# Optimization experiments

Measured on AMD Instinct MI355X. Metric: run time of the kernel, lower is better.

Reference implementation:

```python
import math
import jax
import jax.numpy as jnp
from jax import lax

D_MODEL = 1024
BATCH = 2
SEQ = 8192
DEPTH = 2

GRID_W = 64
CTX_LEN = 256
EPS = 1e-6
F32 = jnp.float32

F_GROUPS = 4
F_GROUP_DIM = D_MODEL // 16
F_WIDTH = F_GROUPS * F_GROUP_DIM
DA_HEADS = 4
DA_QK_DIM = D_MODEL // 16
DA_V_DIM = 2 * DA_QK_DIM
DA_QK_WIDTH = DA_HEADS * 2 * DA_QK_DIM
DA_WIDTH = DA_HEADS * DA_V_DIM
ATT_SCALE = DA_QK_DIM ** -0.5
QBLOCK = 128
ROPE_BASE = 10000.0
CV_WIDTH = D_MODEL // 4
CONV_TAPS = 31
POOL_WINDOWS = (2, 4, 8, 16)
P_GROUP_DIM = D_MODEL // 16
P_WIDTH = len(POOL_WINDOWS) * P_GROUP_DIM
N_BRANCH = 4
D_FF = ((8 * D_MODEL // 3 + 127) // 128) * 128
FFN_TAPS = 3

OFF_F = 0
OFF_Q = OFF_F + F_WIDTH
OFF_K = OFF_Q + DA_QK_WIDTH
OFF_V = OFF_K + DA_QK_WIDTH
OFF_C = OFF_V + DA_WIDTH
OFF_P = OFF_C + 2 * CV_WIDTH
OFF_G = OFF_P + P_WIDTH
IN_WIDTH = OFF_G + N_BRANCH * D_MODEL


def rmsnorm(x, g):
    xf = x.astype(F32)
    y = xf * lax.rsqrt(jnp.mean(xf * xf, axis=-1, keepdims=True) + EPS)
    return (y * g.astype(F32)).astype(x.dtype)


def layernorm(x, g, b):
    xf = x.astype(F32)
    mu = jnp.mean(xf, axis=-1, keepdims=True)
    var = jnp.mean(jnp.square(xf - mu), axis=-1, keepdims=True)
    return ((xf - mu) * lax.rsqrt(var + EPS) * g.astype(F32) + b.astype(F32)).astype(x.dtype)


def dwconv(x, w, b):
    taps = w.shape[0]
    pad = (taps - 1) // 2
    y = lax.conv_general_dilated(x, w[:, None, :].astype(x.dtype), (1,), [(pad, taps - 1 - pad)],
                                 dimension_numbers=('NWC', 'WIO', 'NWC'),
                                 feature_group_count=x.shape[-1])
    return y + b


def axial_tables(rows, dtype):
    nf = DA_QK_DIM // 4
    inv = ROPE_BASE ** (-jnp.arange(nf, dtype=F32) / nf)
    r = jnp.repeat(jnp.arange(rows, dtype=F32), GRID_W)
    col = jnp.tile(jnp.arange(GRID_W, dtype=F32), rows)
    ar = r[:, None] * inv
    ac = col[:, None] * inv
    sh = (rows * GRID_W, 1, 1, nf)
    return (jnp.cos(ar).reshape(sh).astype(dtype), jnp.sin(ar).reshape(sh).astype(dtype),
            jnp.cos(ac).reshape(sh).astype(dtype), jnp.sin(ac).reshape(sh).astype(dtype))


def rot_half(x, cos, sin):
    m = x.shape[-1] // 2
    x1, x2 = x[..., :m], x[..., m:]
    return jnp.concatenate([x1 * cos - x2 * sin, x2 * cos + x1 * sin], axis=-1)


def axial_rope(x, rope):
    cos_r, sin_r, cos_c, sin_c = rope
    n = x.shape[-1] // 2
    return jnp.concatenate([rot_half(x[..., :n], cos_r, sin_r), rot_half(x[..., n:], cos_c, sin_c)], axis=-1)


def diff_attention(q, k, v, lam):
    b, lq = q.shape[0], q.shape[1]
    nb = lq // QBLOCK
    qb = (q * ATT_SCALE).reshape(b, nb, QBLOCK, DA_HEADS, 2, DA_QK_DIM).swapaxes(0, 1)

    def block(qi):
        s = jnp.einsum('bqhmd,bkhmd->bhmqk', qi, k).astype(F32)
        pr = jax.nn.softmax(s, axis=-1)
        w = pr[:, :, 0] - lam * pr[:, :, 1]
        return jnp.einsum('bhqk,bkhd->bqhd', w.astype(v.dtype), v)

    o = lax.map(block, qb)
    return o.swapaxes(0, 1).reshape(b, lq, DA_HEADS, DA_V_DIM)


def fourier_mix(u):
    b, l, _ = u.shape
    ug = u.astype(F32).reshape(b, l, F_GROUPS, F_GROUP_DIM)
    y = jnp.real(jnp.fft.fft2(ug, axes=(1, 3), norm='ortho'))
    return y.reshape(b, l, F_WIDTH).astype(u.dtype)


def conformer_conv(u, dw_w, dw_b, ln_g, ln_b):
    a, gt = jnp.split(u, 2, axis=-1)
    z = a * jax.nn.sigmoid(gt)
    z = dwconv(z, dw_w, dw_b)
    z = layernorm(z, ln_g, ln_b)
    return jax.nn.silu(z)


def multiscale_pool(u, pool_w, pool_scale):
    b, l, _ = u.shape
    uf = u.astype(F32)
    csum = jnp.concatenate([jnp.zeros((b, 1, P_WIDTH), F32), jnp.cumsum(uf, axis=1)], axis=1)
    t = jnp.arange(l)
    means = []
    for g, win in enumerate(POOL_WINDOWS):
        lo = jnp.clip(t - win // 2, 0, l - 1)
        hi = jnp.clip(t + win - win // 2 - 1, 0, l - 1)
        cs = csum[..., g * P_GROUP_DIM:(g + 1) * P_GROUP_DIM]
        cnt = (hi - lo + 1).astype(F32)[None, :, None]
        means.append((cs[:, hi + 1] - cs[:, lo]) / cnt)
    d = (jnp.concatenate(means, axis=-1) - uf).astype(u.dtype)
    d = d.reshape(b, l, len(POOL_WINDOWS), P_GROUP_DIM)
    y = jnp.einsum('blgc,gcd->blgd', d, pool_w).reshape(b, l, P_WIDTH)
    return y * pool_scale


def token_mixer(p, k_ctx, v_ctx, rope, lam, lam_init, subln_g, conv_dw_w, conv_dw_b, conv_ln_g, conv_ln_b,
                pool_w, pool_scale, wo_f, wo_a, wo_c, wo_p, w_out):
    b, l, _ = p.shape
    u_f = p[..., OFF_F:OFF_Q]
    q = p[..., OFF_Q:OFF_K].reshape(b, l, DA_HEADS, 2, DA_QK_DIM)
    k = p[..., OFF_K:OFF_V].reshape(b, l, DA_HEADS, 2, DA_QK_DIM)
    v = p[..., OFF_V:OFF_C].reshape(b, l, DA_HEADS, DA_V_DIM)
    u_c = p[..., OFF_C:OFF_P]
    u_p = p[..., OFF_P:OFF_G]
    gates = jax.nn.sigmoid(p[..., OFF_G:].astype(F32)).astype(p.dtype).reshape(b, l, N_BRANCH, D_MODEL)
    if rope is None:
        keys, vals = k, v
    else:
        q = axial_rope(q, rope)
        keys = jnp.concatenate([k_ctx, axial_rope(k, rope)], axis=1)
        vals = jnp.concatenate([v_ctx, v], axis=1)
    o_a = diff_attention(q, keys, vals, lam)
    o_a = (rmsnorm(o_a, subln_g) * (1.0 - lam_init)).reshape(b, l, DA_WIDTH)
    y = (gates[:, :, 0] * (fourier_mix(u_f) @ wo_f)
         + gates[:, :, 1] * (o_a @ wo_a)
         + gates[:, :, 2] * (conformer_conv(u_c, conv_dw_w, conv_dw_b, conv_ln_g, conv_ln_b) @ wo_c)
         + gates[:, :, 3] * (multiscale_pool(u_p, pool_w, pool_scale) @ wo_p))
    return y @ w_out


def conv_ffn(h, w_up, dw_w, dw_b, w_down):
    val, gt = jnp.split(h @ w_up, 2, axis=-1)
    gt = jax.nn.gelu(dwconv(gt, dw_w, dw_b), approximate=False)
    return (val * gt) @ w_down


def setup_inputs(seed: int = 0) -> dict:
    key = jax.random.key(seed)
    ks = jax.random.split(key, 30)

    def nrm(i, shape, s):
        return jax.random.normal(ks[i], shape, F32) * s

    L, D = DEPTH, D_MODEL
    return {
        "x": nrm(0, (BATCH, SEQ, D), 1.0),
        "c": nrm(1, (BATCH, D), 1.0),
        "ctx": nrm(2, (BATCH, CTX_LEN, D), 1.0),
        "c_ctx": nrm(3, (D,), 1.0),
        "norm1_g": 1.0 + nrm(4, (L, D), 0.02),
        "norm2_g": 1.0 + nrm(5, (L, D), 0.02),
        "ada_w": nrm(6, (L, D, 6 * D), 0.5 * D ** -0.5),
        "ada_b": nrm(7, (L, 6 * D), 0.02),
        "w_in": nrm(8, (L, D, IN_WIDTH), D ** -0.5),
        "lam_q1": nrm(9, (L, DA_QK_DIM), 0.1),
        "lam_k1": nrm(10, (L, DA_QK_DIM), 0.1),
        "lam_q2": nrm(11, (L, DA_QK_DIM), 0.1),
        "lam_k2": nrm(12, (L, DA_QK_DIM), 0.1),
        "subln_g": 1.0 + nrm(13, (L, DA_V_DIM), 0.02),
        "conv_dw_w": nrm(14, (L, CONV_TAPS, CV_WIDTH), CONV_TAPS ** -0.5),
        "conv_dw_b": nrm(15, (L, CV_WIDTH), 0.02),
        "conv_ln_g": 1.0 + nrm(16, (L, CV_WIDTH), 0.02),
        "conv_ln_b": nrm(17, (L, CV_WIDTH), 0.02),
        "pool_w": nrm(18, (L, len(POOL_WINDOWS), P_GROUP_DIM, P_GROUP_DIM), P_GROUP_DIM ** -0.5),
        "pool_scale": 1.0 + nrm(19, (L, P_WIDTH), 0.02),
        "wo_f": nrm(20, (L, F_WIDTH, D), F_WIDTH ** -0.5),
        "wo_a": nrm(21, (L, DA_WIDTH, D), DA_WIDTH ** -0.5),
        "wo_c": nrm(22, (L, CV_WIDTH, D), CV_WIDTH ** -0.5),
        "wo_p": nrm(23, (L, P_WIDTH, D), P_WIDTH ** -0.5),
        "w_out": nrm(24, (L, D, D), D ** -0.5),
        "w_up": nrm(25, (L, D, 2 * D_FF), D ** -0.5),
        "ffn_dw_w": nrm(26, (L, FFN_TAPS, D_FF), FFN_TAPS ** -0.5),
        "ffn_dw_b": nrm(27, (L, D_FF), 0.02),
        "w_down": nrm(28, (L, D_FF, D), D_FF ** -0.5),
        "final_g": 1.0 + nrm(29, (D,), 0.02),
    }


def reference(x, c, ctx, c_ctx, norm1_g, norm2_g, ada_w, ada_b, w_in, lam_q1, lam_k1, lam_q2, lam_k2,
              subln_g, conv_dw_w, conv_dw_b, conv_ln_g, conv_ln_b, pool_w, pool_scale, wo_f, wo_a, wo_c,
              wo_p, w_out, w_up, ffn_dw_w, ffn_dw_b, w_down, final_g):
    b = x.shape[0]
    n_ctx = ctx.shape[1]
    rows = x.shape[1] // GRID_W
    rope = axial_tables(rows, x.dtype)
    for l in range(DEPTH):
        last = l == DEPTH - 1
        lam_init = 0.8 - 0.6 * math.exp(-0.3 * l)
        lam = (jnp.exp(jnp.sum(lam_q1[l].astype(F32) * lam_k1[l].astype(F32)))
               - jnp.exp(jnp.sum(lam_q2[l].astype(F32) * lam_k2[l].astype(F32))) + lam_init)
        mod_x = (jax.nn.silu(c) @ ada_w[l] + ada_b[l])[:, None, :]
        mod_c = (jax.nn.silu(c_ctx) @ ada_w[l] + ada_b[l])[None, None, :]
        sh1, sc1, g1, sh2, sc2, g2 = jnp.split(mod_x, 6, axis=-1)
        csh1, csc1, cg1, csh2, csc2, cg2 = jnp.split(mod_c, 6, axis=-1)

        hc = rmsnorm(ctx, norm1_g[l]) * (1.0 + csc1) + csh1
        if last:
            kv_c = hc @ w_in[l][:, OFF_K:OFF_C]
        else:
            pc = hc @ w_in[l]
            kv_c = pc[..., OFF_K:OFF_C]
        k_c = kv_c[..., :DA_QK_WIDTH].reshape(b, n_ctx, DA_HEADS, 2, DA_QK_DIM)
        v_c = kv_c[..., DA_QK_WIDTH:].reshape(b, n_ctx, DA_HEADS, DA_V_DIM)

        hx = rmsnorm(x, norm1_g[l]) * (1.0 + sc1) + sh1
        x = x + g1 * token_mixer(hx @ w_in[l], k_c, v_c, rope, lam, lam_init, subln_g[l], conv_dw_w[l],
                                 conv_dw_b[l], conv_ln_g[l], conv_ln_b[l], pool_w[l], pool_scale[l],
                                 wo_f[l], wo_a[l], wo_c[l], wo_p[l], w_out[l])
        hx2 = rmsnorm(x, norm2_g[l]) * (1.0 + sc2) + sh2
        x = x + g2 * conv_ffn(hx2, w_up[l], ffn_dw_w[l], ffn_dw_b[l], w_down[l])

        if not last:
            ctx = ctx + cg1 * token_mixer(pc, None, None, None, lam, lam_init, subln_g[l], conv_dw_w[l],
                                          conv_dw_b[l], conv_ln_g[l], conv_ln_b[l], pool_w[l], pool_scale[l],
                                          wo_f[l], wo_a[l], wo_c[l], wo_p[l], w_out[l])
            hc2 = rmsnorm(ctx, norm2_g[l]) * (1.0 + csc2) + csh2
            ctx = ctx + cg2 * conv_ffn(hc2, w_up[l], ffn_dw_w[l], ffn_dw_b[l], w_down[l])
    return rmsnorm(x, final_g)
```

## Files before the change

### kernel.hip

```cpp
#include <hip/hip_runtime.h>
#include <cstdio>
#include <cstdint>

#define LAS __attribute__((address_space(3)))
#define GAS __attribute__((address_space(1)))
typedef unsigned short bf16_t;
typedef short bf16x8 __attribute__((ext_vector_type(8)));
typedef short s16x4 __attribute__((ext_vector_type(4)));
typedef float f32x2 __attribute__((ext_vector_type(2)));
typedef float f32x4 __attribute__((ext_vector_type(4)));
typedef float f32x16 __attribute__((ext_vector_type(16)));
typedef unsigned u32x2 __attribute__((ext_vector_type(2)));
typedef unsigned u32x4 __attribute__((ext_vector_type(4)));

#ifndef ATT_V
#define ATT_V 2
#endif
#ifndef MK_N_LAUNCHES
#define MK_N_LAUNCHES 1
#endif

constexpr int DM = 1024, SEQ = 8192, NBATCH = 2, CTXL = 256;
constexpr int ML = NBATCH * SEQ;
constexpr int MC = NBATCH * CTXL;
// ... 138 lines not shown
                        *(u32x2*)(ZG + (size_t)(R0 + rr) * 256 + (pn - 7) * 128 + bj * 64 + (cl >> 1)) = w; } }
        } else {
#pragma unroll
            for (int ai = 0; ai < 2; ++ai)
#pragma unroll
                for (int m = 0; m < 4; ++m) { const int rr = ai * 128 + m * 16 + rl;
#pragma unroll
                    for (int bj = 0; bj < 2; ++bj) { u32x2 w;
#pragma unroll
                        for (int n = 0; n < 2; ++n) { const f32x4 a = acc[ai][bj][m][n]; unsigned q = 0;
#pragma unroll
                            for (int j = 0; j < 4; ++j) { float s = sigm(a[j]) * 255.0f + 0.5f; s = s < 1.0f ? 1.0f : s; q |= ((unsigned)s) << (8 * j); }
                            if (n == 0) w.x = q; else w.y = q; }
                        *(u32x2*)(G + (size_t)(R0 + rr) * 4096 + (pn - 10) * 256 + bj * 128 + cl) = w; } }
        }
    }
};

struct EpiBf {
    static constexpr bool PERM = true, AFTER_DRAIN = false, RESCALE = false;
    bf16_t* O; int ldc;
    __device__ __forceinline__ void operator()(const f32x4 (&acc)[2][2][4][2], const Unit& u, int wr, int wc, int fr, int fq) const {
        const int row0 = u.pm * 256 + wr * 64 + fr, col0 = u.pn * 256 + wc * 32 + 8 * fq;
#pragma unroll
        for (int ai = 0; ai < 2; ++ai)
#pragma unroll
            for (int m = 0; m < 4; ++m)
#pragma unroll
                for (int bj = 0; bj < 2; ++bj) *(u32x4*)(O + (size_t)(row0 + ai * 128 + m * 16) * ldc + col0 + bj * 128) = pack8(acc[ai][bj][m][0], acc[ai][bj][m][1]);
    }
};

struct EpiRes {
    static constexpr bool PERM = false, AFTER_DRAIN = false, RESCALE = false;
    const float* base_lat; const float* base_ctx; float* out_lat; float* out_ctx; const float* mod; int goff;
    __device__ __forceinline__ void operator()(const f32x4 (&acc)[2][2][4][2], const Unit& u, int wr, int wc, int fr, int fq) const {
        const int pm = u.pm; const bool lat = pm < 64; const int mrow = lat ? (pm >> 5) : 2;
        const float* base = lat ? base_lat + (size_t)pm * 256 * 1024 : base_ctx + (size_t)(pm - 64) * 256 * 1024;
        float* out = lat ? out_lat + (size_t)pm * 256 * 1024 : out_ctx + (size_t)(pm - 64) * 256 * 1024;
        const int col0 = u.pn * 256 + wc * 32 + 4 * fq;
        f32x4 gv[2][2];
#pragma unroll
        for (int bj = 0; bj < 2; ++bj)
#pragma unroll
            for (int n = 0; n < 2; ++n) gv[bj][n] = *(const f32x4*)(mod + mrow * 6144 + goff + col0 + bj * 128 + n * 16);
#pragma unroll
        for (int ai = 0; ai < 2; ++ai)
#pragma unroll
            for (int m = 0; m < 4; ++m) { const size_t ro = (size_t)(ai * 128 + wr * 64 + m * 16 + fr) * 1024 + col0;
#pragma unroll
                for (int bj = 0; bj < 2; ++bj)
#pragma unroll
                    for (int n = 0; n < 2; ++n) { const size_t off = ro + bj * 128 + n * 16; const f32x4 b = *(const f32x4*)(base + off); *(f32x4*)(out + off) = b + gv[bj][n] * acc[ai][bj][m][n]; } }
    }
};

struct EpiVal {
    static constexpr bool PERM = true, AFTER_DRAIN = false, RESCALE = false;
    const bf16_t* GT; bf16_t* H; const float* dww; const float* dwb;
    __device__ __forceinline__ void operator()(const f32x4 (&acc)[2][2][4][2], const Unit& u, int wr, int wc, int fr, int fq) const {
        const int pm = u.pm; const bool lat = pm < 64; const int R0 = pm * 256, t0 = lat ? (R0 & 8191) : 0, L = lat ? 8192 : 256;
        const int rl = wr * 64 + fr;
#pragma unroll
        for (int bj = 0; bj < 2; ++bj) { const int col = u.pn * 256 + bj * 128 + wc * 32 + 8 * fq;
            f32x4 w0[2], w1[2], w2[2], bb[2];
#pragma unroll
            for (int n = 0; n < 2; ++n) { w0[n] = *(const f32x4*)(dww + col + 4 * n); w1[n] = *(const f32x4*)(dww + 2816 + col + 4 * n); w2[n] = *(const f32x4*)(dww + 5632 + col + 4 * n); bb[n] = *(const f32x4*)(dwb + col + 4 * n); }
#pragma unroll
            for (int ai = 0; ai < 2; ++ai) {
#pragma unroll
              for (int mh = 0; mh < 4; mh += 2) {
                u32x4 gm[4], g0[4], gq[4];
#pragma unroll
                for (int m = mh; m < mh + 2; ++m) { const int rr = ai * 128 + m * 16 + rl, t = t0 + rr; const bf16_t* gp = GT + (size_t)(R0 + rr) * 2816 + col;
                    gm[m] = (u32x4){0u, 0u, 0u, 0u}; gq[m] = (u32x4){0u, 0u, 0u, 0u}; g0[m] = *(const u32x4*)gp;
                    if (t > 0) gm[m] = *(const u32x4*)(gp - 2816);
                    if (t < L - 1) gq[m] = *(const u32x4*)(gp + 2816); }
                asm volatile("" ::: "memory");
#pragma unroll
                for (int m = mh; m < mh + 2; ++m) { const int rr = ai * 128 + m * 16 + rl;
                    f32x4 o[2];
#pragma unroll
                    for (int n = 0; n < 2; ++n) { f32x4 c;
#pragma unroll
                        for (int j = 0; j < 4; ++j) { const int e = 4 * n + j; const unsigned wm = gm[m][e >> 1], wz = g0[m][e >> 1], wp = gq[m][e >> 1];
                            const float xm = (e & 1) ? __uint_as_float(wm & 0xffff0000u) : __uint_as_float(wm << 16), xz = (e & 1) ? __uint_as_float(wz & 0xffff0000u) : __uint_as_float(wz << 16),
                                        xp = (e & 1) ? __uint_as_float(wp & 0xffff0000u) : __uint_as_float(wp << 16);
                            c[j] = w0[n][j] * xm + w1[n][j] * xz + w2[n][j] * xp + bb[n][j]; }
                        const f32x2 ga = gelu_pk((f32x2){c[0], c[1]}), gb = gelu_pk((f32x2){c[2], c[3]});
                        const f32x4 v = acc[ai][bj][m][n]; o[n] = (f32x4){v[0] * ga.x, v[1] * ga.y, v[2] * gb.x, v[3] * gb.y}; }
                    *(u32x4*)(H + (size_t)(R0 + rr) * 2816 + col) = pack8(o[0], o[1]); }
                asm volatile("" ::: "memory");
              }
            }
        }
    }
};

struct EpiBranch {
    static constexpr bool PERM = true, AFTER_DRAIN = false, RESCALE = true;
    const unsigned char* G; bf16_t* Y;
    __device__ __forceinline__ void rescale(f32x4 (&acc)[2][2][4][2], const Unit& u, int t, int wr, int wc, int fr, int fq) const {
        const int bp = (t == 4) ? 0 : (t == 12) ? 1 : 2;
        const __amdgpu_buffer_rsrc_t rs = __builtin_amdgcn_make_buffer_rsrc((void*)G, 0, MT * 4096, 0x00020000);
        const int voff = (u.pm * 256 + wr * 64 + fr) * 4096 + u.pn * 256 + wc * 32 + 8 * fq;
#pragma unroll
        for (int ai = 0; ai < 2; ++ai)
#pragma unroll
            for (int m = 0; m < 4; ++m) {
#pragma unroll
                for (int bj = 0; bj < 2; ++bj) { const int so = (ai * 128 + m * 16) * 4096 + bj * 128 + bp * 1024;
                    const u32x2 p = __builtin_bit_cast(u32x2, __builtin_amdgcn_raw_buffer_load_b64(rs, voff, so, 0)), q = __builtin_bit_cast(u32x2, __builtin_amdgcn_raw_buffer_load_b64(rs, voff, so + 1024, 0));
#pragma unroll
                    for (int n = 0; n < 2; ++n) { const unsigned pw = n ? p.y : p.x, qw = n ? q.y : q.x;
#pragma unroll
                        for (int j = 0; j < 4; ++j) acc[ai][bj][m][n][j] *= (float)((pw >> (8 * j)) & 255u) * __builtin_amdgcn_rcpf((float)((qw >> (8 * j)) & 255u)); } }
                asm volatile("" ::: "memory"); }
    }
    __device__ __forceinline__ void operator()(const f32x4 (&acc)[2][2][4][2], const Unit& u, int wr, int wc, int fr, int fq) const {
        const int row0 = u.pm * 256 + wr * 64 + fr, col0 = u.pn * 256 + wc * 32 + 8 * fq;
#pragma unroll
        for (int ai = 0; ai < 2; ++ai)
#pragma unroll
            for (int m = 0; m < 4; ++m)
#pragma unroll
                for (int bj = 0; bj < 2; ++bj) { const size_t r = (size_t)(row0 + ai * 128 + m * 16); const u32x2 p = *(const u32x2*)(G + r * 4096 + 3072 + col0 + bj * 128);
                    f32x4 o[2];
#pragma unroll
                    for (int n = 0; n < 2; ++n) { const unsigned pw = n ? p.y : p.x;
#pragma unroll
                        for (int j = 0; j < 4; ++j) o[n][j] = acc[ai][bj][m][n][j] * ((float)((pw >> (8 * j)) & 255u) * (1.0f / 255.0f)); }
                    *(u32x4*)(Y + r * 1024 + col0 + bj * 128) = pack8(o[0], o[1]); }
    }
};


struct SplitKOrder {
    int nsl, ksl, G, c;
    __device__ __forceinline__ bool next(int i, Unit& u) const { const int L = i * G + c; if (L >= 8 * nsl) return false; u.pm = (L >> 2) & 1; u.pn = L & 3; u.sl = L >> 3; u.ko = u.sl * ksl; return true; }
    __device__ __forceinline__ void a_ready(const Unit&) const {}
    __device__ __forceinline__ void done(const Unit&) const {}
};
struct EpiSlab {
    static constexpr bool PERM = false, AFTER_DRAIN = false, RESCALE = false;
    float* slab;
    __device__ __forceinline__ void operator()(const f32x4 (&acc)[2][2][4][2], const Unit& u, int wr, int wc, int fr, int fq) const {
        float* o = slab + (size_t)u.sl * 512 * 1024 + (size_t)(u.pm * 256 + wr * 64 + fr) * 1024 + u.pn * 256 + wc * 32 + 4 * fq;
#pragma unroll
        for (int ai = 0; ai < 2; ++ai)
#pragma unroll
// ... 647 lines not shown
        transpose_item<0>(S.w_down, 1024, 0, (bf16_t*)(ws + WS_WDN), DFF, 0, 32, scr, r, lane);
    }
}

__device__ __forceinline__ void mod_phase(const float* c, const float* c_ctx, const float* ada_w, const float* ada_b, float* MOD, LAS unsigned char* lds, int vcu, int G, int tid, int wave, int lane) {
    LAS float* sil = (LAS float*)lds;
    LAS float* red = (LAS float*)(lds + 12288);
    for (int i = tid; i < 3072; i += 512) { const float v = i < 2048 ? c[i] : c_ctx[i - 2048]; sil[i] = v * sigm(v); }
    __syncthreads();
    for (int item = vcu; item < 192; item += G) {
        const int l = item / 96, n = (item % 96) * 64 + lane;
        const float* W = ada_w + (size_t)l * 1024 * 6144 + n;
        float a0 = 0.f, a1 = 0.f, a2 = 0.f;
        for (int k = wave * 128; k < wave * 128 + 128; k += 8) { float w[8];
#pragma unroll
            for (int i = 0; i < 8; ++i) w[i] = W[(size_t)(k + i) * 6144];
#pragma unroll
            for (int i = 0; i < 8; ++i) { a0 += sil[k + i] * w[i]; a1 += sil[1024 + k + i] * w[i]; a2 += sil[2048 + k + i] * w[i]; } }
        red[(wave * 3 + 0) * 64 + lane] = a0; red[(wave * 3 + 1) * 64 + lane] = a1; red[(wave * 3 + 2) * 64 + lane] = a2;
        __syncthreads();
        if (wave < 3) { float s = ada_b[l * 6144 + n];
#pragma unroll
            for (int w = 0; w < 8; ++w) s += red[(w * 3 + wave) * 64 + lane];
            MOD[(size_t)(l * 3 + wave) * 6144 + n] = s; }
        __syncthreads();
    }
}
__device__ __forceinline__ void tables_phase(float* ROPE, f32x2* TW, int gt, int NGT) {
    for (int i = gt; i < 192 * 16; i += NGT) { const int pos = i >> 4, f = i & 15; const float inv = powf(10000.0f, -(float)f / 16.0f); const float ang = (float)(pos < 128 ? pos : pos - 128) * inv;
        float s, c; sincosf(ang, &s, &c); ROPE[pos * 32 + f] = c; ROPE[pos * 32 + 16 + f] = s; }
    for (int i = gt; i < 8192; i += NGT) { float s, c; sincospif((float)i * (1.0f / 4096.0f), &s, &c); TW[i] = (f32x2){c, -s}; }
}

__device__ __forceinline__ void norm_phase(const float* src_lat, const float* src_ctx, int nrows, const float* gamma, const float* mod, int shoff, int scoff, bf16_t* HX, int gw, int NGW, int lane,
                                           const float* slab = nullptr, int nsl = 0, const float* cgate = nullptr, float* ctx_out = nullptr) {
    for (int m0 = gw; m0 < nrows; m0 += 4 * NGW) {
        f32x4 v[4][4]; float s[4];
#pragma unroll
        for (int u = 0; u < 4; ++u) { const int m = m0 + u * NGW; s[u] = 0.f;
            if (m < nrows) { const float* xr = m < ML ? src_lat + (size_t)m * DM : src_ctx + (size_t)(m - ML) * DM;
#pragma unroll
                for (int j = 0; j < 4; ++j) v[u][j] = ((const f32x4*)xr)[lane + 64 * j];
                if (slab && m >= ML) {
#pragma unroll
                    for (int j = 0; j < 4; ++j) { f32x4 a = {0.f, 0.f, 0.f, 0.f};
                        for (int sl = 0; sl < nsl; ++sl) a += ((const f32x4*)(slab + (size_t)sl * 512 * 1024 + (size_t)(m - ML) * DM))[lane + 64 * j];
                        v[u][j] += ((const f32x4*)cgate)[lane + 64 * j] * a; ((f32x4*)(ctx_out + (size_t)(m - ML) * DM))[lane + 64 * j] = v[u][j]; } } } }
#pragma unroll
        for (int u = 0; u < 4; ++u) { const int m = m0 + u * NGW; if (m < nrows) {
#pragma unroll
            for (int j = 0; j < 4; ++j) s[u] += (v[u][j].x * v[u][j].x + v[u][j].y * v[u][j].y) + (v[u][j].z * v[u][j].z + v[u][j].w * v[u][j].w);
            const float rstd = 1.0f / sqrtf(wave_sum(s[u]) * (1.0f / DM) + EPS);
            const float* md = mod + (m < SEQ ? 0 : m < ML ? 1 : 2) * 6144;
#pragma unroll
            for (int j = 0; j < 4; ++j) { const int col = 4 * lane + 256 * j;
                const f32x4 g = *(const f32x4*)(gamma + col), sc = *(const f32x4*)(md + scoff + col), sh = *(const f32x4*)(md + shoff + col);
                const f32x4 o = v[u][j] * rstd * g * (sc + 1.0f) + sh;
                u32x2 w; w.x = pk2(o.x, o.y); w.y = pk2(o.z, o.w); *(u32x2*)(HX + (size_t)m * DM + col) = w; } } }
    }
}
__device__ __forceinline__ void final_norm_phase(float* x, const float* gamma, int gw, int NGW, int lane) {
    for (int m0 = gw; m0 < ML; m0 += 4 * NGW) {
        f32x4 v[4][4];
#pragma unroll
        for (int u = 0; u < 4; ++u) { const int m = m0 + u * NGW; if (m < ML) {
#pragma unroll
            for (int j = 0; j < 4; ++j) v[u][j] = ((const f32x4*)(x + (size_t)m * DM))[lane + 64 * j]; } }
#pragma unroll
        for (int u = 0; u < 4; ++u) { const int m = m0 + u * NGW; if (m < ML) { float s = 0.f;
#pragma unroll
            for (int j = 0; j < 4; ++j) s += (v[u][j].x * v[u][j].x + v[u][j].y * v[u][j].y) + (v[u][j].z * v[u][j].z + v[u][j].w * v[u][j].w);
            const float rstd = 1.0f / sqrtf(wave_sum(s) * (1.0f / DM) + EPS);
#pragma unroll
            for (int j = 0; j < 4; ++j) { const f32x4 g = *(const f32x4*)(gamma + 4 * lane + 256 * j); ((f32x4*)(x + (size_t)m * DM))[lane + 64 * j] = v[u][j] * rstd * g; } } }
    }
}

#define SWZ(row, colB) ((row) * 256 + ((colB) ^ (((row) & 7) << 4)))
__device__ __forceinline__ int crow_(int r, int hi) { return (r & 3) + 8 * (r >> 2) + 4 * hi; }
__device__ __forceinline__ bf16x8 pack_bf8(const float* v) { u32x4 w; w.x = pk2(v[0], v[1]); w.y = pk2(v[2], v[3]); w.z = pk2(v[4], v[5]); w.w = pk2(v[6], v[7]); return __builtin_bit_cast(bf16x8, w); }
__device__ __forceinline__ void fft1_phase(const bf16_t* UF, const f32x2* TW, unsigned* FA, LAS unsigned char* lds, int vcu, int G, int tid, int wave, int lane) {
    const int tr = wave >> 1, tc = wave & 1, r32 = lane & 31, hi = lane >> 5;
    bf16x8 aRe[8], aIm[8];
#pragma unroll
    for (int ks = 0; ks < 8; ++ks) { float cv[8], sv[8];
#pragma unroll
        for (int j = 0; j < 8; ++j) { const int idx = ((32 * tr + r32) * (16 * ks + 8 * hi + j)) & 127; float s, c; sincospif((float)idx * (1.0f / 64.0f), &s, &c); cv[j] = c; sv[j] = -s; }
        aRe[ks] = pack_bf8(cv); aIm[ks] = pack_bf8(sv); }
    for (int item = vcu; item < 512; item += G) {
        const int b = item >> 8, g = (item >> 6) & 3, l2 = item & 63;
#pragma unroll
        for (int i = 0; i < 2; ++i) { const int q = tid + 512 * i, l1 = q >> 3, c8 = (q & 7) * 8;
            const u32x4 v = *(const u32x4*)(UF + (size_t)(b * SEQ + 64 * l1 + l2) * 256 + g * 64 + c8);
#pragma unroll
            for (int e = 0; e < 8; ++e) { const unsigned w = v[e >> 1]; *(LAS bf16_t*)(lds + SWZ(c8 + e, l1 * 2)) = (bf16_t)((e & 1) ? (w >> 16) : (w & 0xffffu)); } }
        __syncthreads();
        f32x16 re = {}, im = {};
#pragma unroll
        for (int ks = 0; ks < 8; ++ks) { const bf16x8 bx = *(const LAS bf16x8*)(lds + SWZ(32 * tc + r32, (16 * ks + 8 * hi) * 2));
            re = __builtin_amdgcn_mfma_f32_32x32x16_bf16(aRe[ks], bx, re, 0, 0, 0); im = __builtin_amdgcn_mfma_f32_32x32x16_bf16(aIm[ks], bx, im, 0, 0, 0); }
        unsigned* dst = FA + ((size_t)((b * 4 + g) * 64 + l2) * 128) * 64 + 32 * tc + r32;
#pragma unroll
        for (int r = 0; r < 16; ++r) { const int k1 = 32 * tr + crow_(r, hi); const f32x2 t = TW[k1 * l2];
            dst[(size_t)k1 * 64] = pk2(re[r] * t.x - im[r] * t.y, re[r] * t.y + im[r] * t.x); }
        __syncthreads();
    }
}
// ... 198 lines not shown
#define WSRC(S, l) WSrc S; S.w_in = PTR(8) + (size_t)(l) * 1024 * NIN; S.wo_f = PTR(20) + (size_t)(l) * 256 * 1024; S.wo_a = PTR(21) + (size_t)(l) * 512 * 1024; \
    S.wo_c = PTR(22) + (size_t)(l) * 256 * 1024; S.wo_p = PTR(23) + (size_t)(l) * 256 * 1024; S.w_out = PTR(24) + (size_t)(l) * 1024 * 1024; \
    S.w_up = PTR(25) + (size_t)(l) * 1024 * 2 * DFF; S.w_down = PTR(28) + (size_t)(l) * DFF * 1024;
#define ws WSP
#define MOD ((float*)(WSP + WS_MOD))
#define ROPE ((float*)(WSP + WS_ROPE))
#define TW ((f32x2*)(WSP + WS_TW))
#define XC ((float*)(WSP + WS_XC))
#define HX ((bf16_t*)(WSP + WS_HX))
#define FA ((f32x2*)(WSP + WS_FA))
#define Qb ((bf16_t*)(WSP + WS_Q))
#define Kb ((bf16_t*)(WSP + WS_K))
#define Vb ((bf16_t*)(WSP + WS_V))
#define Yb ((bf16_t*)(WSP + WS_Y))
#define Gb (WSP + WS_G)
#define ACAT ((bf16_t*)(WSP + WS_ACAT))
#define UF ((bf16_t*)(WSP + WS_UF))
#define ZG ((bf16_t*)(WSP + WS_ZG))
#define UP ((bf16_t*)(WSP + WS_UP))
#define GT ((bf16_t*)(WSP + WS_GT))
#define Hb ((bf16_t*)(WSP + WS_H))

    for (int rep = 0; rep < NREP(0); ++rep) if (PH_EN(0) && IN(0)) { FRESH();
        mod_phase(PTR(1), PTR(3), PTR(6), PTR(7), MOD, L, vcu, G, tid, wave, lane);
        tables_phase(ROPE, TW, vcu * 512 + tid, G * 512);
        for (int i = vcu * 512 + tid; i < MC * DM / 4; i += G * 512) ((f32x4*)XC)[i] = ((const f32x4*)PTR(2))[i];
        WSRC(S0, 0); convert_A(S0, ws, scr, gw, NGW, lane); convert_B(S0, ws, scr, gw, NGW, lane);
        if (BOTH(0)) GRID_BAR();
    }
#pragma nounroll
    for (int l = 0; l < 2; ++l) {
        const int pb = 1 + 10 * l;
#define mod (MOD + l * 3 * 6144)
#define xl ((l == 0) ? PTR(0) : (const float*)OUTP)
#define xc ((l == 0) ? PTR(2) : (const float*)XC)
        const int Mact = (l == 0) ? MT : ML;
        for (int rep = 0; rep < NREP(1); ++rep) if (PH_EN(1) && IN(pb)) { FRESH(); if (l == 0) norm_phase(xl, xc, MT, PTR(4) + l * DM, mod, 0, 1024, HX, gw, NGW, lane);
            else norm_phase(xl, xc, MT, PTR(4) + l * DM, mod, 0, 1024, HX, gw, NGW, lane, (const float*)Gb, 11, MOD + 2 * 6144 + 5120, XC);
            if (BOTH(pb)) GRID_BAR(); }
        for (int rep = 0; rep < NREP(2); ++rep) if (PH_EN(2) && IN(pb + 1)) { FRESH();
            pg8::Gemm g{HX, (const bf16_t*)(ws + WS_WA), MT, NIN, 1024}; pg8::StaticOrder S; S.init(MT, NIN, G, bx);
            pg8::EpiIn E{UF, ZG, UP, Qb, Kb, Vb, Gb, ROPE};
            pg8::gemm_phase<pg8::EpiIn, pg8::StaticOrder, true, true>(L, g, S, E, tid);
            if (BOTH(pb + 1)) GRID_BAR();
        }
        for (int rep = 0; rep < NREP(3); ++rep) if (PH_EN(3) && IN(pb + 2)) { FRESH();
            for (int r1 = 0; r1 < ((X1REP & 1) ? 2 : 1); ++r1) if (X1M & 1) fft1_phase(UF, TW, (unsigned*)FA, L, vcu, G, tid, wave, lane);
            for (int r1 = 0; r1 < ((X1REP & 2) ? 2 : 1); ++r1) if (X1M & 2) for (int it = vcu; it < Mact / 64; it += G) conv_item(it, ZG, PTR(14) + l * 31 * 256, PTR(15) + l * 256, PTR(16) + l * 256, PTR(17) + l * 256, ACAT, L, tid, wave, lane);
            for (int r1 = 0; r1 < ((X1REP & 4) ? 2 : 1); ++r1) if (X1M & 4) pool_phase(UP, PTR(18) + l * 4 * 4096, PTR(19) + l * 256, ACAT, Mact / 64, (vcu + 248) % G, L, G, tid, wave, lane);
            if ((X1M & 8) && l == 0) for (int it = (vcu + 224) % G; it < 32; it += G) ctxdft_item(it, UF, ACAT, L, tid, wave, lane);
            if (l == 0) {
                const float lam_init = 0.2f;
                const float d1 = wave_sum(PTR(9)[lane] * PTR(10)[lane]), d2 = wave_sum(PTR(11)[lane] * PTR(12)[lane]);
                const float lam = __builtin_bit_cast(float, __builtin_amdgcn_readfirstlane(__builtin_bit_cast(int, expf(d1) - expf(d2) + lam_init)));
                for (int v = (vcu + 200) % G; v < 16; v += G) { const int b = v >> 3, h = (v >> 1) & 3, row0 = ML + b * CTXL + (v & 1) * 128;
                    att2::attn_unit<0>(Qb + (size_t)row0 * 512 + h * 128, Kb + (size_t)b * KVL * 512 + h * 128, Vb + (size_t)b * KVL * 512 + h * 128, CTXL,
                                       ACAT + (size_t)row0 * KCAT + 256 + h * 128, lam, 1.0f - lam_init, PTR(13), (char*)lds, tid); }
            }
            WSRC(S1, 1);
            for (int r1 = 0; r1 < ((X1REP & 16) ? 2 : 1); ++r1) if (!(X1M & 16)) {} else if (l == 0) convert_A(S1, ws, scr, gw, NGW, lane); else convert_B(S1, ws, scr, gw, NGW, lane);
            if (BOTH(pb + 2)) GRID_BAR();
        }
        for (int rep = 0; rep < NREP(4); ++rep) if (PH_EN(4) && IN(pb + 3)) { FRESH();
            if (ATTM & 1) fft2_phase((const unsigned*)FA, ACAT, L, vcu, G, tid, wave, lane);
            const float lam_init = (l == 0) ? 0.2f : 0.35550906759096926f;
            const float d1 = wave_sum(PTR(9)[l * 64 + lane] * PTR(10)[l * 64 + lane]), d2 = wave_sum(PTR(11)[l * 64 + lane] * PTR(12)[l * 64 + lane]);
            const float lam = __builtin_bit_cast(float, __builtin_amdgcn_readfirstlane(__builtin_bit_cast(int, expf(d1) - expf(d2) + lam_init)));
            const int nun = 512;
            if (ATTM & 2) for (int u = vcu; u < nun; u += G) {
                int b, h, row0, nkeys;
                if (u < 512) { const int x = (u & 255) >> 5, qb = (u & 31) + 32 * (u >> 8); b = x >> 2; h = x & 3; row0 = b * SEQ + qb * 128; nkeys = KVL; }
                else { const int v = u - 512; b = v >> 3; h = (v >> 1) & 3; row0 = ML + b * CTXL + (v & 1) * 128; nkeys = CTXL; }
#if ATT_V == 2
                att2::attn_unit<0>(Qb + (size_t)row0 * 512 + h * 128,
#else
                att::attn_unit<0>(Qb + (size_t)row0 * 512 + h * 128,
#endif
                               Kb + (size_t)b * KVL * 512 + h * 128, Vb + (size_t)b * KVL * 512 + h * 128, nkeys,
                               ACAT + (size_t)row0 * KCAT + 256 + h * 128, lam, 1.0f - lam_init, PTR(13) + l * 128, (char*)lds, tid);
            }
            if (l == 0) {
                pg8::Gemm gc{ACAT + (size_t)ML * KCAT, (const bf16_t*)(ws + WS_WCAT), MC, 1024, 256, KCAT}; pg8::BranchSliceOrder Sc{G, bx};
                pg8::EpiSlab Ec{(float*)UF};
                pg8::gemm_phase<pg8::EpiSlab, pg8::BranchSliceOrder, true, true>(L, gc, Sc, Ec, tid);
            }
#if defined(ATT_PROBE)
            int tid2 = tid, vcu2 = vcu; asm volatile("" : "+v"(tid2), "+s"(vcu2));
            for (int u = vcu2; u < 512; u += G) {
                const int x = (u & 255) >> 5, qb = (u & 31) + 32 * (u >> 8), b = x >> 2, h = x & 3, row0 = b * SEQ + qb * 128;
                att2::attn_unit<ATT_PROBE>(Qb + (size_t)row0 * 512 + h * 128, Kb + (size_t)b * KVL * 512 + h * 128, Vb + (size_t)b * KVL * 512 + h * 128, KVL,
                               Hb + (size_t)row0 * KCAT + 256 + h * 128, lam, 1.0f - lam_init, PTR(13) + l * 128, (char*)lds, tid2);
            }
#endif
            if (BOTH(pb + 3)) GRID_BAR();
        }
        for (int rep = 0; rep < NREP(5); ++rep) if (PH_EN(5) && IN(pb + 4)) { FRESH();
            if (l == 0) ctx_gate_combine((const float*)UF, Gb + (size_t)ML * 4096, Yb + (size_t)ML * 1024, gw, NGW, lane);
            pg8::Gemm g{ACAT, (const bf16_t*)(ws + WS_WCAT), ML, 1024, KCAT}; pg8::StaticOrder S; S.init(ML, 1024, G, bx);
            pg8::EpiBranch E{Gb, Yb};
            pg8::gemm_phase<pg8::EpiBranch, pg8::StaticOrder, true, true>(L, g, S, E, tid);
            if (BOTH(pb + 4)) GRID_BAR();
        }
        for (int rep = 0; rep < (l == 0 ? NREP(6) : 1); ++rep) if (PH_EN(6) && IN(pb + 5)) { FRESH();
            pg8::Gemm g{Yb, (const bf16_t*)(ws + WS_WOUT), ML, 1024, 1024}; pg8::StaticOrder S; S.init(ML, 1024, G, bx);
            pg8::EpiRes E{xl, xc, OUTP, XC, mod, 2048};
            pg8::gemm_phase<pg8::EpiRes, pg8::StaticOrder, true, true>(L, g, S, E, tid);
            if (l == 0) {
                pg8::Gemm gc{Yb + (size_t)ML * 1024, (const bf16_t*)(ws + WS_WOUT), MC, 1024, 256, 1024}; pg8::SplitKOrder Sc{4, 256, G, bx};
                pg8::EpiSlab Ec{(float*)Gb};
                pg8::gemm_phase<pg8::EpiSlab, pg8::SplitKOrder, true, true>(L, gc, Sc, Ec, tid);
            }
            if (BOTH(pb + 5)) GRID_BAR();
        }
        for (int rep = 0; rep < NREP(7); ++rep) if (PH_EN(7) && IN(pb + 6)) { FRESH(); if (l == 0) norm_phase(OUTP, XC, Mact, PTR(5) + l * DM, mod, 3072, 4096, HX, gw, NGW, lane, (const float*)Gb, 4, mod + 2 * 6144 + 2048, XC);
            else norm_phase(OUTP, XC, Mact, PTR(5) + l * DM, mod, 3072, 4096, HX, gw, NGW, lane);
            if (BOTH(pb + 6)) GRID_BAR(); }
        for (int rep = 0; rep < NREP(8); ++rep) if (PH_EN(8) && IN(pb + 7)) { FRESH();
            pg8::Gemm g{HX, (const bf16_t*)(ws + WS_WUPG), Mact, DFF, 1024}; pg8::StaticOrder S; S.init(Mact, DFF, G, bx);
            pg8::EpiBf E{GT, DFF};
            pg8::gemm_phase<pg8::EpiBf, pg8::StaticOrder, true, true>(L, g, S, E, tid);
            if (BOTH(pb + 7)) GRID_BAR();
        }
        for (int rep = 0; rep < NREP(9); ++rep) if (PH_EN(9) && IN(pb + 8)) { FRESH();
            pg8::Gemm g{HX, (const bf16_t*)(ws + WS_WUPV), Mact, DFF, 1024}; pg8::StaticOrder S; S.init(Mact, DFF, G, bx);
            pg8::EpiVal E{GT, Hb, PTR(26) + l * 3 * DFF, PTR(27) + l * DFF};
            pg8::gemm_phase<pg8::EpiVal, pg8::StaticOrder, true, true>(L, g, S, E, tid);
            if (BOTH(pb + 8)) GRID_BAR();
        }
        if (PH_EN(10) && IN(pb + 9)) { FRESH();
            pg8::Gemm g{Hb, (const bf16_t*)(ws + WS_WDN), ML, 1024, DFF}; pg8::StaticOrder S; S.init(ML, 1024, G, bx);
            pg8::EpiRes E{OUTP, XC, OUTP, XC, mod, 5120};
            pg8::gemm_phase<pg8::EpiRes, pg8::StaticOrder, true, true>(L, g, S, E, tid);
            if (l == 0) {
                pg8::Gemm gc{Hb + (size_t)ML * DFF, (const bf16_t*)(ws + WS_WDN), MC, 1024, 256, DFF}; pg8::SplitKOrder Sc{11, 256, G, bx};
                pg8::EpiSlab Ec{(float*)Gb};
                pg8::gemm_phase<pg8::EpiSlab, pg8::SplitKOrder, true, true>(L, gc, Sc, Ec, tid);
            }
            if (BOTH(pb + 9)) GRID_BAR();
        }
    }
    if (PH_EN(11) && IN(21)) { FRESH(); final_norm_phase(OUTP, PTR(29), gw, NGW, lane); }
#undef IN
#undef BOTH
#undef mod
#undef xl
#undef xc
#undef ws
#undef MOD
#undef ROPE
#undef TW
#undef XC
#undef HX
#undef FA
#undef Qb
#undef Kb
#undef Vb
#undef Yb
#undef Gb
#undef ACAT
#undef UF
#undef ZG
#undef UP
#undef GT
#undef Hb
#undef PTR
#undef OUTP
#undef WSP
}

extern "C" void kernel_launch(void* const* d_in, const int* in_sizes, int n_in, void* d_out, int out_size, void* d_ws, size_t ws_size, hipStream_t stream) {
    static int grid = 0;
    if (grid == 0) {
        if (n_in != 30 || in_sizes[0] != ML * DM || out_size != ML * DM || ws_size < WS_END) {
            fprintf(stderr, "kernel_launch: unexpected shapes: n_in %d in0 %d out %d ws %zu (need >= %zu)\n", n_in, n_in > 0 ? in_sizes[0] : -1, out_size, ws_size, (size_t)WS_END); grid = -1; return; }
        int dev = 0, cus = 0, per_cu = 0;
        if (hipGetDevice(&dev) != hipSuccess || hipDeviceGetAttribute(&cus, hipDeviceAttributeMultiprocessorCount, dev) != hipSuccess) { grid = -1; return; }
        if (hipFuncSetAttribute((const void*)fwd_kernel, hipFuncAttributeMaxDynamicSharedMemorySize, LDS_BYTES) != hipSuccess) { fprintf(stderr, "kernel_launch: hipFuncSetAttribute failed\n"); grid = -1; return; }
        if (hipOccupancyMaxActiveBlocksPerMultiprocessor(&per_cu, (const void*)fwd_kernel, 512, LDS_BYTES) != hipSuccess || per_cu < 1) {
// ... 15 lines not shown
```

Before: 2.698 ms.

## Store latent residual stream in bf16 and batch branch rescale loads

The latent residual stream between layers now lives in bf16 instead of f32. The residual GEMM epilogues read and write bf16 through a permuted-layout pack, and the norm phases and the final norm unpack bf16 on load. This roughly halves the residual read/write traffic in the memory-bound epilogues and norms, at the cost of lower residual precision. The branch rescale epilogue also issues all of its buffer loads before doing any arithmetic, so the loads overlap.

```diff
diff --git a/kernel.hip b/kernel.hip
--- a/kernel.hip
+++ b/kernel.hip
@@ -194,26 +194,29 @@
 };
 
 struct EpiRes {
-    static constexpr bool PERM = false, AFTER_DRAIN = false, RESCALE = false;
-    const float* base_lat; const float* base_ctx; float* out_lat; float* out_ctx; const float* mod; int goff;
+    static constexpr bool PERM = true, AFTER_DRAIN = false, RESCALE = false;
+    const float* base_f32; const bf16_t* base_bf; const float* base_ctx; bf16_t* out_bf; float* out_ctx; const float* mod; int goff;
     __device__ __forceinline__ void operator()(const f32x4 (&acc)[2][2][4][2], const Unit& u, int wr, int wc, int fr, int fq) const {
         const int pm = u.pm; const bool lat = pm < 64; const int mrow = lat ? (pm >> 5) : 2;
-        const float* base = lat ? base_lat + (size_t)pm * 256 * 1024 : base_ctx + (size_t)(pm - 64) * 256 * 1024;
-        float* out = lat ? out_lat + (size_t)pm * 256 * 1024 : out_ctx + (size_t)(pm - 64) * 256 * 1024;
-        const int col0 = u.pn * 256 + wc * 32 + 4 * fq;
+        const int col0 = u.pn * 256 + wc * 32 + 8 * fq;
         f32x4 gv[2][2];
 #pragma unroll
         for (int bj = 0; bj < 2; ++bj)
 #pragma unroll
-            for (int n = 0; n < 2; ++n) gv[bj][n] = *(const f32x4*)(mod + mrow * 6144 + goff + col0 + bj * 128 + n * 16);
+            for (int n = 0; n < 2; ++n) gv[bj][n] = *(const f32x4*)(mod + mrow * 6144 + goff + col0 + bj * 128 + 4 * n);
 #pragma unroll
         for (int ai = 0; ai < 2; ++ai)
 #pragma unroll
-            for (int m = 0; m < 4; ++m) { const size_t ro = (size_t)(ai * 128 + wr * 64 + m * 16 + fr) * 1024 + col0;
-#pragma unroll
-                for (int bj = 0; bj < 2; ++bj)
-#pragma unroll
-                    for (int n = 0; n < 2; ++n) { const size_t off = ro + bj * 128 + n * 16; const f32x4 b = *(const f32x4*)(base + off); *(f32x4*)(out + off) = b + gv[bj][n] * acc[ai][bj][m][n]; } }
+            for (int m = 0; m < 4; ++m) { const size_t ro = (size_t)((lat ? pm : pm - 64) * 256 + ai * 128 + wr * 64 + m * 16 + fr) * 1024 + col0;
+#pragma unroll
+                for (int bj = 0; bj < 2; ++bj) { const size_t off = ro + bj * 128; f32x4 b0, b1;
+                    if (!lat) { b0 = *(const f32x4*)(base_ctx + off); b1 = *(const f32x4*)(base_ctx + off + 4); }
+                    else if (base_f32) { b0 = *(const f32x4*)(base_f32 + off); b1 = *(const f32x4*)(base_f32 + off + 4); }
+                    else { const u32x4 w = *(const u32x4*)(base_bf + off);
+                        b0 = (f32x4){__uint_as_float(w.x << 16), __uint_as_float(w.x & 0xffff0000u), __uint_as_float(w.y << 16), __uint_as_float(w.y & 0xffff0000u)};
+                        b1 = (f32x4){__uint_as_float(w.z << 16), __uint_as_float(w.z & 0xffff0000u), __uint_as_float(w.w << 16), __uint_as_float(w.w & 0xffff0000u)}; }
+                    const f32x4 o0 = b0 + gv[bj][0] * acc[ai][bj][m][0], o1 = b1 + gv[bj][1] * acc[ai][bj][m][1];
+                    if (lat) *(u32x4*)(out_bf + off) = pack8(o0, o1); else { *(f32x4*)(out_ctx + off) = o0; *(f32x4*)(out_ctx + off + 4) = o1; } } }
     }
 };
 
@@ -266,18 +269,26 @@
         const int bp = (t == 4) ? 0 : (t == 12) ? 1 : 2;
         const __amdgpu_buffer_rsrc_t rs = __builtin_amdgcn_make_buffer_rsrc((void*)G, 0, MT * 4096, 0x00020000);
         const int voff = (u.pm * 256 + wr * 64 + fr) * 4096 + u.pn * 256 + wc * 32 + 8 * fq;
+        u32x2 p[2][4][2], q[2][4][2];
 #pragma unroll
         for (int ai = 0; ai < 2; ++ai)
 #pragma unroll
-            for (int m = 0; m < 4; ++m) {
+            for (int m = 0; m < 4; ++m)
 #pragma unroll
                 for (int bj = 0; bj < 2; ++bj) { const int so = (ai * 128 + m * 16) * 4096 + bj * 128 + bp * 1024;
-                    const u32x2 p = __builtin_bit_cast(u32x2, __builtin_amdgcn_raw_buffer_load_b64(rs, voff, so, 0)), q = __builtin_bit_cast(u32x2, __builtin_amdgcn_raw_buffer_load_b64(rs, voff, so + 1024, 0));
-#pragma unroll
-                    for (int n = 0; n < 2; ++n) { const unsigned pw = n ? p.y : p.x, qw = n ? q.y : q.x;
-#pragma unroll
-                        for (int j = 0; j < 4; ++j) acc[ai][bj][m][n][j] *= (float)((pw >> (8 * j)) & 255u) * __builtin_amdgcn_rcpf((float)((qw >> (8 * j)) & 255u)); } }
-                asm volatile("" ::: "memory"); }
+                    p[ai][m][bj] = __builtin_bit_cast(u32x2, __builtin_amdgcn_raw_buffer_load_b64(rs, voff, so, 0)); q[ai][m][bj] = __builtin_bit_cast(u32x2, __builtin_amdgcn_raw_buffer_load_b64(rs, voff, so + 1024, 0)); }
+        asm volatile("" ::: "memory");
+#pragma unroll
+        for (int ai = 0; ai < 2; ++ai)
+#pragma unroll
+            for (int m = 0; m < 4; ++m)
+#pragma unroll
+                for (int bj = 0; bj < 2; ++bj)
+#pragma unroll
+                    for (int n = 0; n < 2; ++n) { const unsigned pw = n ? p[ai][m][bj].y : p[ai][m][bj].x, qw = n ? q[ai][m][bj].y : q[ai][m][bj].x;
+#pragma unroll
+                        for (int j = 0; j < 4; ++j) acc[ai][bj][m][n][j] *= (float)((pw >> (8 * j)) & 255u) * __builtin_amdgcn_rcpf((float)((qw >> (8 * j)) & 255u)); }
+        asm volatile("" ::: "memory");
     }
     __device__ __forceinline__ void operator()(const f32x4 (&acc)[2][2][4][2], const Unit& u, int wr, int wc, int fr, int fq) const {
         const int row0 = u.pm * 256 + wr * 64 + fr, col0 = u.pn * 256 + wc * 32 + 8 * fq;
@@ -991,15 +1002,20 @@
     for (int i = gt; i < 8192; i += NGT) { float s, c; sincospif((float)i * (1.0f / 4096.0f), &s, &c); TW[i] = (f32x2){c, -s}; }
 }
 
-__device__ __forceinline__ void norm_phase(const float* src_lat, const float* src_ctx, int nrows, const float* gamma, const float* mod, int shoff, int scoff, bf16_t* HX, int gw, int NGW, int lane,
+template <bool LATBF>
+__device__ __forceinline__ void norm_phase(const void* src_lat_, const float* src_ctx, int nrows, const float* gamma, const float* mod, int shoff, int scoff, bf16_t* HX, int gw, int NGW, int lane,
                                            const float* slab = nullptr, int nsl = 0, const float* cgate = nullptr, float* ctx_out = nullptr) {
     for (int m0 = gw; m0 < nrows; m0 += 4 * NGW) {
         f32x4 v[4][4]; float s[4];
 #pragma unroll
         for (int u = 0; u < 4; ++u) { const int m = m0 + u * NGW; s[u] = 0.f;
-            if (m < nrows) { const float* xr = m < ML ? src_lat + (size_t)m * DM : src_ctx + (size_t)(m - ML) * DM;
-#pragma unroll
-                for (int j = 0; j < 4; ++j) v[u][j] = ((const f32x4*)xr)[lane + 64 * j];
+            if (m < nrows) {
+                if (LATBF && m < ML) { const u32x2* xb = (const u32x2*)((const bf16_t*)src_lat_ + (size_t)m * DM);
+#pragma unroll
+                    for (int j = 0; j < 4; ++j) { const u32x2 w = xb[lane + 64 * j]; v[u][j] = (f32x4){__uint_as_float(w.x << 16), __uint_as_float(w.x & 0xffff0000u), __uint_as_float(w.y << 16), __uint_as_float(w.y & 0xffff0000u)}; } }
+                else { const float* xr = m < ML ? (const float*)src_lat_ + (size_t)m * DM : src_ctx + (size_t)(m - ML) * DM;
+#pragma unroll
+                    for (int j = 0; j < 4; ++j) v[u][j] = ((const f32x4*)xr)[lane + 64 * j]; }
                 if (slab && m >= ML) {
 #pragma unroll
                     for (int j = 0; j < 4; ++j) { f32x4 a = {0.f, 0.f, 0.f, 0.f};
@@ -1018,20 +1034,20 @@
                 u32x2 w; w.x = pk2(o.x, o.y); w.y = pk2(o.z, o.w); *(u32x2*)(HX + (size_t)m * DM + col) = w; } } }
     }
 }
-__device__ __forceinline__ void final_norm_phase(float* x, const float* gamma, int gw, int NGW, int lane) {
+__device__ __forceinline__ void final_norm_phase(const bf16_t* xb, float* out, const float* gamma, int gw, int NGW, int lane) {
     for (int m0 = gw; m0 < ML; m0 += 4 * NGW) {
         f32x4 v[4][4];
 #pragma unroll
-        for (int u = 0; u < 4; ++u) { const int m = m0 + u * NGW; if (m < ML) {
-#pragma unroll
-            for (int j = 0; j < 4; ++j) v[u][j] = ((const f32x4*)(x + (size_t)m * DM))[lane + 64 * j]; } }
+        for (int u = 0; u < 4; ++u) { const int m = m0 + u * NGW; if (m < ML) { const u32x2* xr = (const u32x2*)(xb + (size_t)m * DM);
+#pragma unroll
+            for (int j = 0; j < 4; ++j) { const u32x2 w = xr[lane + 64 * j]; v[u][j] = (f32x4){__uint_as_float(w.x << 16), __uint_as_float(w.x & 0xffff0000u), __uint_as_float(w.y << 16), __uint_as_float(w.y & 0xffff0000u)}; } } }
 #pragma unroll
         for (int u = 0; u < 4; ++u) { const int m = m0 + u * NGW; if (m < ML) { float s = 0.f;
 #pragma unroll
             for (int j = 0; j < 4; ++j) s += (v[u][j].x * v[u][j].x + v[u][j].y * v[u][j].y) + (v[u][j].z * v[u][j].z + v[u][j].w * v[u][j].w);
             const float rstd = 1.0f / sqrtf(wave_sum(s) * (1.0f / DM) + EPS);
 #pragma unroll
-            for (int j = 0; j < 4; ++j) { const f32x4 g = *(const f32x4*)(gamma + 4 * lane + 256 * j); ((f32x4*)(x + (size_t)m * DM))[lane + 64 * j] = v[u][j] * rstd * g; } } }
+            for (int j = 0; j < 4; ++j) { const f32x4 g = *(const f32x4*)(gamma + 4 * lane + 256 * j); ((f32x4*)(out + (size_t)m * DM))[lane + 64 * j] = v[u][j] * rstd * g; } } }
     }
 }
 
@@ -1296,11 +1312,11 @@
     for (int l = 0; l < 2; ++l) {
         const int pb = 1 + 10 * l;
 #define mod (MOD + l * 3 * 6144)
-#define xl ((l == 0) ? PTR(0) : (const float*)OUTP)
+#define XBF ((bf16_t*)OUTP)
 #define xc ((l == 0) ? PTR(2) : (const float*)XC)
         const int Mact = (l == 0) ? MT : ML;
-        for (int rep = 0; rep < NREP(1); ++rep) if (PH_EN(1) && IN(pb)) { FRESH(); if (l == 0) norm_phase(xl, xc, MT, PTR(4) + l * DM, mod, 0, 1024, HX, gw, NGW, lane);
-            else norm_phase(xl, xc, MT, PTR(4) + l * DM, mod, 0, 1024, HX, gw, NGW, lane, (const float*)Gb, 11, MOD + 2 * 6144 + 5120, XC);
+        for (int rep = 0; rep < NREP(1); ++rep) if (PH_EN(1) && IN(pb)) { FRESH(); if (l == 0) norm_phase<false>(PTR(0), xc, MT, PTR(4) + l * DM, mod, 0, 1024, HX, gw, NGW, lane);
+            else norm_phase<true>(XBF, xc, MT, PTR(4) + l * DM, mod, 0, 1024, HX, gw, NGW, lane, (const float*)Gb, 11, MOD + 2 * 6144 + 5120, XC);
             if (BOTH(pb)) GRID_BAR(); }
         for (int rep = 0; rep < NREP(2); ++rep) if (PH_EN(2) && IN(pb + 1)) { FRESH();
             pg8::Gemm g{HX, (const bf16_t*)(ws + WS_WA), MT, NIN, 1024}; pg8::StaticOrder S; S.init(MT, NIN, G, bx);
@@ -1367,7 +1383,7 @@
         }
         for (int rep = 0; rep < (l == 0 ? NREP(6) : 1); ++rep) if (PH_EN(6) && IN(pb + 5)) { FRESH();
             pg8::Gemm g{Yb, (const bf16_t*)(ws + WS_WOUT), ML, 1024, 1024}; pg8::StaticOrder S; S.init(ML, 1024, G, bx);
-            pg8::EpiRes E{xl, xc, OUTP, XC, mod, 2048};
+            pg8::EpiRes E{l == 0 ? PTR(0) : (const float*)nullptr, XBF, xc, XBF, XC, mod, 2048};
             pg8::gemm_phase<pg8::EpiRes, pg8::StaticOrder, true, true>(L, g, S, E, tid);
             if (l == 0) {
                 pg8::Gemm gc{Yb + (size_t)ML * 1024, (const bf16_t*)(ws + WS_WOUT), MC, 1024, 256, 1024}; pg8::SplitKOrder Sc{4, 256, G, bx};
@@ -1376,8 +1392,8 @@
             }
             if (BOTH(pb + 5)) GRID_BAR();
         }
-        for (int rep = 0; rep < NREP(7); ++rep) if (PH_EN(7) && IN(pb + 6)) { FRESH(); if (l == 0) norm_phase(OUTP, XC, Mact, PTR(5) + l * DM, mod, 3072, 4096, HX, gw, NGW, lane, (const float*)Gb, 4, mod + 2 * 6144 + 2048, XC);
-            else norm_phase(OUTP, XC, Mact, PTR(5) + l * DM, mod, 3072, 4096, HX, gw, NGW, lane);
+        for (int rep = 0; rep < NREP(7); ++rep) if (PH_EN(7) && IN(pb + 6)) { FRESH(); if (l == 0) norm_phase<true>(XBF, XC, Mact, PTR(5) + l * DM, mod, 3072, 4096, HX, gw, NGW, lane, (const float*)Gb, 4, mod + 2 * 6144 + 2048, XC);
+            else norm_phase<true>(XBF, XC, Mact, PTR(5) + l * DM, mod, 3072, 4096, HX, gw, NGW, lane);
             if (BOTH(pb + 6)) GRID_BAR(); }
         for (int rep = 0; rep < NREP(8); ++rep) if (PH_EN(8) && IN(pb + 7)) { FRESH();
             pg8::Gemm g{HX, (const bf16_t*)(ws + WS_WUPG), Mact, DFF, 1024}; pg8::StaticOrder S; S.init(Mact, DFF, G, bx);
@@ -1393,7 +1409,7 @@
         }
         if (PH_EN(10) && IN(pb + 9)) { FRESH();
             pg8::Gemm g{Hb, (const bf16_t*)(ws + WS_WDN), ML, 1024, DFF}; pg8::StaticOrder S; S.init(ML, 1024, G, bx);
-            pg8::EpiRes E{OUTP, XC, OUTP, XC, mod, 5120};
+            pg8::EpiRes E{(const float*)nullptr, XBF, XC, l == 0 ? XBF : HX, XC, mod, 5120};
             pg8::gemm_phase<pg8::EpiRes, pg8::StaticOrder, true, true>(L, g, S, E, tid);
             if (l == 0) {
                 pg8::Gemm gc{Hb + (size_t)ML * DFF, (const bf16_t*)(ws + WS_WDN), MC, 1024, 256, DFF}; pg8::SplitKOrder Sc{11, 256, G, bx};
@@ -1403,11 +1419,11 @@
             if (BOTH(pb + 9)) GRID_BAR();
         }
     }
-    if (PH_EN(11) && IN(21)) { FRESH(); final_norm_phase(OUTP, PTR(29), gw, NGW, lane); }
+    if (PH_EN(11) && IN(21)) { FRESH(); final_norm_phase(HX, OUTP, PTR(29), gw, NGW, lane); }
 #undef IN
 #undef BOTH
 #undef mod
-#undef xl
+#undef XBF
 #undef xc
 #undef ws
 #undef MOD
```

Result: faster. 2.604 ms (-3.5%).
